# Performance work log

Measured on AMD Instinct MI355X. Metric: run time of the kernel, lower is better.

Reference implementation:

```python
import math
import jax
import jax.numpy as jnp
from jax import lax


D_MODEL = 2048
BATCH = 2
SEQ = 8192
DEPTH = 4

GRID_W = 64
CTX_LEN = 256
RMS_EPS = 1e-6
N_MOD = 6
HEAD_DIM = 128
A_WIDTH = D_MODEL // 2
A_Q_HEADS = A_WIDTH // HEAD_DIM
A_KV_HEADS = max(1, A_Q_HEADS // 4)
A_GROUP = A_Q_HEADS // A_KV_HEADS
WINDOW = 128
BLOCK = 128
ROPE_BASE = 10000.0
NEG_INF = -1e30
B_WIDTH = D_MODEL - A_WIDTH
HY_EMB = 33
HY_BANDS = (HY_EMB - 1) // 2
HY_HIDDEN = 64
HY_FAST_DECAY = 0.3
HY_SLOW_DECAY = 1.5
HY_TARGET = 1e-2
S5_GROUP = 16
S5_GROUPS = D_MODEL // S5_GROUP
S5_STATE = 64
S5_DT_MIN = 1e-3
S5_DT_MAX = 1e-1
D_FF = ((8 * D_MODEL // 3 + 127) // 128) * 128
N_EVEN = (DEPTH + 1) // 2
N_ODD = DEPTH // 2
Q_COLS = A_Q_HEADS * HEAD_DIM
KV_COLS = A_KV_HEADS * HEAD_DIM
HY_COLS = 3 * B_WIDTH
IN_COLS = Q_COLS + 2 * KV_COLS + HY_COLS


def rmsnorm(x, g):
    xf = x.astype(jnp.float32)
    y = xf * lax.rsqrt(jnp.mean(xf * xf, axis=-1, keepdims=True) + RMS_EPS)
    return (y * g.astype(jnp.float32)).astype(x.dtype)


def modulate(x, g, shift, scale):
    return rmsnorm(x, g) * (1.0 + scale) + shift


def dwconv3(u, w, b):
    up = jnp.pad(u, ((0, 0), (1, 1), (0, 0)))
    return up[:, :-2] * w[0] + up[:, 1:-1] * w[1] + up[:, 2:] * w[2] + b


def axial_rope_tables(n):
    rows = n // GRID_W
    row = jnp.broadcast_to(jnp.arange(rows, dtype=jnp.float32)[:, None], (rows, GRID_W)).reshape(-1)
    col = jnp.broadcast_to(jnp.arange(GRID_W, dtype=jnp.float32)[None, :], (rows, GRID_W)).reshape(-1)
    half = HEAD_DIM // 2
    inv_freq = ROPE_BASE ** (-jnp.arange(0, half, 2, dtype=jnp.float32) / half)
    ang = jnp.concatenate([row[:, None] * inv_freq, col[:, None] * inv_freq], axis=-1)
    return jnp.cos(ang), jnp.sin(ang)


def apply_axial_rope(x, cos, sin):
    qd = HEAD_DIM // 4
    c = cos[None, :, None, :]
    s = sin[None, :, None, :]
    cr, cc = c[..., :qd], c[..., qd:]
    sr, sc = s[..., :qd], s[..., qd:]
    x1, x2, x3, x4 = jnp.split(x.astype(jnp.float32), 4, axis=-1)
    out = jnp.concatenate([x1 * cr - x2 * sr, x2 * cr + x1 * sr, x3 * cc - x4 * sc, x4 * cc + x3 * sc], axis=-1)
    return out.astype(x.dtype)


def window_attention(q, k, v, kc, vc, sink):
    bsz, n = q.shape[0], q.shape[1]
    nc = kc.shape[1]
    nb = n // BLOCK
    scale = HEAD_DIM ** -0.5
    qb = q.reshape(bsz, nb, BLOCK, A_KV_HEADS, A_GROUP, HEAD_DIM)
    pad = ((0, 0), (BLOCK, BLOCK), (0, 0), (0, 0))
    kp, vp = jnp.pad(k, pad), jnp.pad(v, pad)

    def band(t):
        return jnp.concatenate([t[:, i * BLOCK:i * BLOCK + n].reshape(bsz, nb, BLOCK, A_KV_HEADS, HEAD_DIM) for i in range(3)], axis=2)

    kb, vb = band(kp), band(vp)
    qi = jnp.arange(BLOCK)[:, None]
    kj = jnp.arange(3 * BLOCK)[None, :]
    kpos = (jnp.arange(nb) * BLOCK - BLOCK)[:, None, None] + kj[None]
    valid = (jnp.abs(kj - BLOCK - qi) <= WINDOW)[None] & (kpos >= 0) & (kpos < n)
    s_band = jnp.einsum('bnqhgd,bnkhd->bnhgqk', qb, kb).astype(jnp.float32) * scale
    s_band = jnp.where(valid[None, :, None, None], s_band, NEG_INF)
    s_ctx = jnp.einsum('bnqhgd,bchd->bnhgqc', qb, kc).astype(jnp.float32) * scale
    s_sink = jnp.broadcast_to(sink.astype(jnp.float32).reshape(A_KV_HEADS, A_GROUP)[None, None, :, :, None, None], s_band.shape[:-1] + (1,))
    p = jax.nn.softmax(jnp.concatenate([s_band, s_ctx, s_sink], axis=-1), axis=-1).astype(v.dtype)
    nk = 3 * BLOCK
    o = jnp.einsum('bnhgqk,bnkhd->bnqhgd', p[..., :nk], vb) + jnp.einsum('bnhgqc,bchd->bnqhgd', p[..., nk:nk + nc], vc)
    return o.reshape(bsz, n, Q_COLS)


def context_attention(qc, kc, vc, sink):
    bsz, nc = qc.shape[0], qc.shape[1]
    scale = HEAD_DIM ** -0.5
    qg = qc.reshape(bsz, nc, A_KV_HEADS, A_GROUP, HEAD_DIM)
    s = jnp.einsum('bqhgd,bkhd->bhgqk', qg, kc).astype(jnp.float32) * scale
    s_sink = jnp.broadcast_to(sink.astype(jnp.float32).reshape(A_KV_HEADS, A_GROUP)[None, :, :, None, None], s.shape[:-1] + (1,))
    p = jax.nn.softmax(jnp.concatenate([s, s_sink], axis=-1), axis=-1).astype(vc.dtype)
    o = jnp.einsum('bhgqk,bkhd->bqhgd', p[..., :nc], vc)
    return o.reshape(bsz, nc, Q_COLS)


def hyena_filter(n, w1, b1, w2, b2, w3, freq):
    f32 = jnp.float32
    t = jnp.linspace(0.0, 1.0, n, dtype=f32)[:, None]
    w = (2.0 * math.pi / n) * jnp.arange(n, dtype=f32)
    bands = jnp.linspace(1e-4, HY_BANDS - 1, HY_BANDS, dtype=f32)
    ang = w[:, None] * bands[None, :]
    z = jnp.concatenate([t, jnp.cos(ang), -jnp.sin(ang)], axis=-1)
    fr = freq.astype(f32)
    hid = jnp.sin(fr * (z @ w1.astype(f32) + b1.astype(f32)))
    hid = jnp.sin(fr * (hid @ w2.astype(f32) + b2.astype(f32)))
    filt = (hid @ w3.astype(f32)).reshape(n, 2, B_WIDTH)
    max_decay = math.log(HY_TARGET) / HY_FAST_DECAY
    min_decay = math.log(HY_TARGET) / HY_SLOW_DECAY
    deltas = jnp.linspace(min_decay, max_decay, B_WIDTH, dtype=f32)
    decay = jnp.exp(-t * jnp.abs(deltas)[None, :])
    filt = filt * decay[:, None, :]
    circ = jnp.concatenate([filt[:, 0], jnp.zeros((1, B_WIDTH), f32), filt[:0:-1, 1]], axis=0)
    return circ / jnp.sum(jnp.abs(circ), axis=0, keepdims=True)


def long_conv(u, circ):
    n = u.shape[1]
    cf = jnp.fft.rfft(circ, n=2 * n, axis=0)
    uf = jnp.fft.rfft(u.astype(jnp.float32), n=2 * n, axis=1)
    return jnp.fft.irfft(uf * cf[None], n=2 * n, axis=1)[:, :n].astype(u.dtype)


def hyena(z, conv_w, conv_b, circ, bias):
    p = dwconv3(z, conv_w, conv_b)
    x0, x1, v = jnp.split(p, 3, axis=-1)
    v = v * x1
    v = long_conv(v, circ) + v * bias
    return v * x0


def conv_ffn(h, w_up, conv_w, conv_b, w_down):
    u = dwconv3(h @ w_up, conv_w, conv_b)
    gate, val = jnp.split(u, 2, axis=-1)
    return (jax.nn.silu(gate) * val) @ w_down


def attn_hyena_mixer(h, hc, w_in, w_out, sink, hy_conv_w, hy_conv_b, f_w1, f_b1, f_w2, f_b2, f_w3, f_freq, hy_bias, ctx_out):
    bsz, n = h.shape[0], h.shape[1]
    nc = hc.shape[1]
    cuts = [Q_COLS, Q_COLS + KV_COLS, Q_COLS + 2 * KV_COLS]
    q, k, v, zb = jnp.split(h @ w_in, cuts, axis=-1)
    cos, sin = axial_rope_tables(n)
    q = apply_axial_rope(q.reshape(bsz, n, A_Q_HEADS, HEAD_DIM), cos, sin)
    k = apply_axial_rope(k.reshape(bsz, n, A_KV_HEADS, HEAD_DIM), cos, sin)
    v = v.reshape(bsz, n, A_KV_HEADS, HEAD_DIM)
    if ctx_out:
        qc, kc, vc, zbc = jnp.split(hc @ w_in, cuts, axis=-1)
    else:
        kc, vc = jnp.split(hc @ w_in[:, Q_COLS:Q_COLS + 2 * KV_COLS], 2, axis=-1)
    kc = kc.reshape(bsz, nc, A_KV_HEADS, HEAD_DIM)
    vc = vc.reshape(bsz, nc, A_KV_HEADS, HEAD_DIM)
    y_a = window_attention(q, k, v, kc, vc, sink)
    y_b = hyena(zb, hy_conv_w, hy_conv_b, hyena_filter(n, f_w1, f_b1, f_w2, f_b2, f_w3, f_freq), hy_bias)
    y = jnp.concatenate([y_a, y_b], axis=-1) @ w_out
    if not ctx_out:
        return y, None
    yc_a = context_attention(qc.reshape(bsz, nc, A_Q_HEADS, HEAD_DIM), kc, vc, sink)
    yc_b = hyena(zbc, hy_conv_w, hy_conv_b, hyena_filter(nc, f_w1, f_b1, f_w2, f_b2, f_w3, f_freq), hy_bias)
    yc = jnp.concatenate([yc_a, yc_b], axis=-1) @ w_out
    return y, yc


def _lin_combine(e1, e2):
    a1, b1 = e1
    a2, b2 = e2
    return a1 * a2, a2 * b1 + b2


def s5_scan(u, lam_bar, b_bar, s0, reverse):
    bu = jnp.einsum('bngj,gpj->bngp', u.astype(jnp.complex64), b_bar)
    if s0 is not None:
        idx = -1 if reverse else 0
        bu = bu.at[:, idx].add(lam_bar * s0)
    a = jnp.broadcast_to(lam_bar, bu.shape)
    _, s = lax.associative_scan(_lin_combine, (a, bu), reverse=reverse, axis=1)
    return s


def s5_mixer(h, hc, lam_re, lam_im, log_step, b_re, b_im, c_re, c_im, d, w_glu, b_glu, ctx_out):
    f32 = jnp.float32
    lam = lax.complex(lam_re.astype(f32), lam_im.astype(f32))
    lam_bar = jnp.exp(lam * jnp.exp(log_step.astype(f32))[..., None])
    b_bar = ((lam_bar - 1.0) / lam)[..., None] * lax.complex(b_re.astype(f32), b_im.astype(f32))
    c_mat = lax.complex(c_re.astype(f32), c_im.astype(f32))
    d_g = d.astype(f32).reshape(S5_GROUPS, S5_GROUP)

    def groups(t):
        return t.astype(f32).reshape(t.shape[0], t.shape[1], S5_GROUPS, S5_GROUP)

    def readout(s, dirn):
        return jnp.real(jnp.einsum('bngp,gjp->bngj', s, c_mat[dirn]))

    def glu(t, ref):
        g = jax.nn.gelu(t.reshape(ref.shape).astype(ref.dtype))
        a, gt = jnp.split(g @ w_glu + b_glu, 2, axis=-1)
        return a * jax.nn.sigmoid(gt)

    u, uc = groups(h), groups(hc)
    y = d_g * u
    yc = d_g * uc if ctx_out else None
    for dirn, rev in ((0, False), (1, True)):
        s_ctx = s5_scan(uc, lam_bar[dirn], b_bar[dirn], None, rev)
        s_end = s_ctx[:, 0] if rev else s_ctx[:, -1]
        y = y + readout(s5_scan(u, lam_bar[dirn], b_bar[dirn], s_end, rev), dirn)
        if ctx_out:
            yc = yc + readout(s_ctx, dirn)
    return glu(y, h), (glu(yc, hc) if ctx_out else None)


def setup_inputs(seed: int = 0) -> dict:
    key = jax.random.key(seed)
    ks = iter(jax.random.split(key, 40))
    f32 = jnp.float32

    def nrm(shape, std):
        return std * jax.random.normal(next(ks), shape, f32)

    D = D_MODEL
# ... rest of the reference not shown
```

## Files before the change

kernel.hip:

```cpp
#include <hip/hip_runtime.h>
#include <cstdio>
#include <cstdint>
namespace pg8 {
#define PG8_LAS __attribute__((address_space(3)))
typedef unsigned short bf16_t;
typedef short bf16x8 __attribute__((ext_vector_type(8)));
typedef float f32x4 __attribute__((ext_vector_type(4)));
typedef unsigned u32x4 __attribute__((ext_vector_type(4)));
typedef unsigned u32x2 __attribute__((ext_vector_type(2)));
constexpr int BM = 256, BK = 64, HALF = 128, HTB = HALF * BK * 2  , STAGE_BYTES = 8 * HTB, NXCD = 8, WGM = 4;

__host__ __device__ __forceinline__ int lds_byte(int r, int c) { const int st = (r >> 4) * 2 + (c >> 5), rr = r & 15, cc = c & 31, ob = rr * 64 + cc * 2; return st * 1024 + (ob ^ (((ob >> 9) & 1) << 5)); }
__host__ __device__ __forceinline__ void stage_rc(int b, int& R, int& C) { const int st = b / 1024, sb = b % 1024, swz = sb ^ (((sb >> 9) & 1) << 5); R = (st >> 1) * 16 + swz / 64; C = (st & 1) * 32 + (swz % 64) / 2; }
__host__ __device__ __forceinline__ int perm32(int rho) { const int n = rho >> 4, i = rho & 15; return 8 * (i >> 2) + 4 * n + (i & 3); }

struct Unit { int pm, pn, kind, nt; const char* a; const char* b; };
struct Gemm { int lda, ldb; };

__host__ __device__ __forceinline__ void tile_map(int wgid, int nM, int nN, int& pm, int& pn, const int wgm = WGM) {
    const int nwg = nM * nN;
    { const int q = nwg / NXCD, r = nwg % NXCD, xcd = wgid % NXCD, off = wgid / NXCD; wgid = (xcd < r ? xcd * (q + 1) : r * (q + 1) + (xcd - r) * q) + off; }
    const int nig = wgm * nN, gid = wgid / nig, fm = gid * wgm, gsz = (nM - fm) < wgm ? (nM - fm) : wgm;
    pm = fm + ((wgid % nig) % gsz); pn = (wgid % nig) / gsz;
}
// ... 187 lines not shown
                    for (int bj = 0; bj < 2; ++bj) { *(f32x4*)(rowp + bj * HALF) = acc[ai][bj][m][0] + bv[bj][0]; *(f32x4*)(rowp + bj * HALF + 4) = acc[ai][bj][m][1] + bv[bj][1]; } }
        } else {
            const int row0 = u.pm * BM + wr * 64 + fr;
#pragma unroll
            for (int ai = 0; ai < 2; ++ai)
#pragma unroll
                for (int m = 0; m < 4; ++m) { bf16_t* rowp = O + (size_t)(row0 + ai * HALF + m * 16) * ldc + col0;
#pragma unroll
                    for (int bj = 0; bj < 2; ++bj) { const f32x4 v0 = acc[ai][bj][m][0] + bv[bj][0], v1 = acc[ai][bj][m][1] + bv[bj][1];
                        u32x4 w; w.x = cvt_pk_bf16(v0[0], v0[1]); w.y = cvt_pk_bf16(v0[2], v0[3]); w.z = cvt_pk_bf16(v1[0], v1[1]); w.w = cvt_pk_bf16(v1[2], v1[3]);
                        *(u32x4*)(rowp + bj * HALF) = w; } }
        }
    }
};
struct OrderSplit {
    int nN, G, c, nt_full, nmain, nchunk, split, ktype, amode, wgm; const char* A; const char* Bt; size_t ta, tb;
    __device__ size_t aoff(int pm, int k0) const { if (!amode) return (size_t)pm * ta + (size_t)k0 * BK * 2; const int cr0 = pm < 64 ? ((pm >> 5) * 512 + (pm & 31) * 16) : (1024 + (pm - 64) * 16); return (size_t)cr0 * 512 + (size_t)k0 * (4 * 1280 * 256 * 2); }
    __device__ void init(const void* A_, const void* Bt_, int N, int K, int lda, int ldb, int split_, int G_, int c_, int amode_ = 0, int wgm_ = WGM) { amode = amode_; wgm = wgm_; nN = N / BM; G = G_; c = c_; nt_full = K / BK; nmain = (NLAT / BM) * nN; ktype = (K == 2048) ? 0 : 1; nchunk = ktype ? 15 : 8; split = split_;
        A = (const char*)A_; Bt = (const char*)Bt_; ta = (size_t)BM * lda * 2; tb = (size_t)BM * ldb * 2; }
    __device__ bool next(int i, Unit& u) const {
        const long L = (long)i * G + c;
        if (L < nmain) { tile_map((int)L, NLAT / BM, nN, u.pm, u.pn, wgm); u.kind = 0; u.nt = nt_full; u.a = A + aoff(u.pm, 0); u.b = Bt + (size_t)u.pn * tb; return true; }
        if (!split) return false;
        const int s = (int)(L - nmain); if (s >= 2 * nN * nchunk) return false;
        const int tile = s / nchunk, chunk = s - tile * nchunk; const int pmc = tile / nN; u.pn = tile - pmc * nN; u.pm = NLAT / BM + pmc; u.kind = 16 + chunk;
        int k0, ntc; if (ktype == 0) { k0 = chunk * 4; ntc = 4; } else if (chunk < 13) { k0 = chunk * 6; ntc = 6; } else { k0 = 78 + (chunk - 13) * 4; ntc = 4; }
        u.nt = ntc; u.a = A + aoff(u.pm, k0); u.b = Bt + (size_t)u.pn * tb + (size_t)k0 * BK * 2; return true;
    }
};
typedef __bf16 bf16x2v_ __attribute__((ext_vector_type(2)));
__device__ __forceinline__ unsigned cvt_pk_c(float lo, float hi) { const f32x2 v = {lo, hi}; const bf16x2v_ b = __builtin_convertvector(v, bf16x2v_); return __builtin_bit_cast(unsigned, b); }
#define DPP0(src, ctrl) __builtin_bit_cast(float, __builtin_amdgcn_update_dpp(0, __builtin_bit_cast(int, (float)(src)), (ctrl), 0xf, 0xf, true))
__device__ __forceinline__ void up_panel(int pm, int& seq0, int& seqlen, int& g0) {
    int p; if (pm < 66) { const int b = pm / 33; p = pm - 33 * b; seq0 = b * SEQ; seqlen = SEQ; } else { const int c = pm - 66; p = c & 1; seq0 = NLAT + (c >> 1) * CTXL; seqlen = CTXL; }
    g0 = seq0 + 254 * p - 1;
}
template <int REP_ = 1> struct EpiUpGlu {
// ... 205 lines not shown
            const unsigned tg = og / nx;
            if (og + 1u == (tg + 1u) * nx) xb_add(&bar[XB_TOPGEN], 1u);
            else XB_SPIN(xb_ld(&bar[XB_TOPGEN]) == tg, bar);
            __builtin_amdgcn_fence(__ATOMIC_ACQUIRE, "agent");
            xb_add(&bar[XB_XGEN(b.x)], 1u);
            asm volatile("s_waitcnt vmcnt(0)" ::: "memory");
        } else {
            XB_SPIN(xb_ld(&bar[XB_XGEN(b.x)]) == gen, bar);
            __builtin_amdgcn_fence(__ATOMIC_ACQUIRE, "agent");
            asm volatile("s_waitcnt vmcnt(0)" ::: "memory");
        }
    }
    __syncthreads();
}

constexpr size_t MiB = 1u << 20;
constexpr size_t WS_CTL = 0, CTL_BYTES = 1 * MiB;
constexpr size_t WS_MOD = 1 * MiB;
constexpr size_t WS_MODP = 2 * MiB;
constexpr size_t WS_TAB = 7 * MiB;
constexpr size_t WS_HID = 8 * MiB;
constexpr size_t WS_LAML = 13 * MiB;
constexpr size_t WS_XC = 14 * MiB;
constexpr size_t WS_FILTC = 18 * MiB;
constexpr size_t WS_FILT = 22 * MiB;
constexpr size_t WS_TT = 150 * MiB;
constexpr size_t WS_WW = 214 * MiB;
constexpr size_t WS_WUP = 246 * MiB;
constexpr size_t WS_WDOWN = 418 * MiB;
constexpr size_t WS_WIN = 504 * MiB;
// ... 21 lines not shown
#pragma unroll
    for (int o = 1; o < 64; o <<= 1) v += __shfl_xor(v, o);
    return v;
}
DI float block_sum(const Frame& F, float v, LAS float* red) {
    v = wave_sum(v);
    __syncthreads();
    if (F.lane == 0) red[F.wave] = v;
    __syncthreads();
    float t = 0.f;
#pragma unroll
    for (int i = 0; i < NWAVES; ++i) t += red[i];
    return t;
}

DI void transpose_item(const Frame& F, const float* W, int K, int N, bf16* WT, int item, int mode) {
    const int nb = N >> 7; const int kb = item / nb, nbk = item - kb * nb; const int k0 = kb * 64, n0 = nbk * 128;
    LAS unsigned short* tile = (LAS unsigned short*)F.lds;
    const int tn = (F.tid & 31) * 4, tk = (F.tid >> 5) * 4;
    const int nd = n0 + tn; int ns = nd;
    if (mode == 2) { const int tile = nd >> 8, pp = nd & 255; ns = ((pp >> 2) & 1) * DFF + 128 * tile + 4 * (pp >> 3); }
    if (mode == 1 && nd < 1280) { const int d = nd & 127, gi = d >> 3, n = (d >> 2) & 1; ns = (nd & ~127) + ((gi < 8) ? 0 : 64) + 32 * n + 4 * (gi & 7); }
    f32x4 v[4];
#pragma unroll
    for (int i = 0; i < 4; ++i) v[i] = *(const f32x4*)(W + (size_t)(k0 + tk + i) * N + ns);
#pragma unroll
    for (int e = 0; e < 4; ++e) { u32x2 w; w.x = pk2(v[0][e], v[1][e]); w.y = pk2(v[2][e], v[3][e]); *(LAS u32x2*)(tile + (tn + e) * 72 + tk) = w; }
    __syncthreads();
#pragma unroll
    for (int i = 0; i < 2; ++i) { const int p = F.tid + 512 * i, n = p >> 3, kc = p & 7;
        const u32x4 w = *(const LAS u32x4*)(tile + n * 72 + kc * 8);
        *(u32x4*)(WT + (size_t)(n0 + n) * K + k0 + kc * 8) = w; }
    __syncthreads();
}
DI void modp_unit(const Frame& F, const Params& P, int u) {
    const int cb = u % 24, lk = u / 24, kc = lk & 7, l = lk >> 3;
    LAS float* sv = (LAS float*)F.lds;
    for (int i = F.tid; i < 768; i += NTHR) { const int r = i >> 8, k = i & 255, kk = kc * 256 + k; const float v = (r < 2) ? P.in[1][r * DM + kk] : P.in[3][kk]; sv[i] = v / (1.0f + expf(-v)); }
    __syncthreads();
    const int j = cb * 512 + F.tid; const float* w = P.in[4] + ((size_t)l * DM + kc * 256) * (NMOD * DM) + j;
    float a0 = 0.f, a1 = 0.f, a2 = 0.f;
#pragma unroll 1
    for (int k0 = 0; k0 < 256; k0 += 32) { float wv[32];
#pragma unroll
        for (int k = 0; k < 32; ++k) wv[k] = __builtin_nontemporal_load(w + (size_t)(k0 + k) * (NMOD * DM));
#pragma unroll
        for (int k = 0; k < 32; ++k) { a0 += sv[k0 + k] * wv[k]; a1 += sv[256 + k0 + k] * wv[k]; a2 += sv[512 + k0 + k] * wv[k]; } }
    float* mp = (float*)(P.ws + WS_MODP) + (size_t)(l * 8 + kc) * 3 * (NMOD * DM) + j;
    mp[0] = a0; mp[NMOD * DM] = a1; mp[2 * NMOD * DM] = a2;
// ... 86 lines not shown
        const float wr_ = pw[((dir * 64 + p) * 17 + pwr) * 2], wi_ = pw[((dir * 64 + p) * 17 + pwr) * 2 + 1];
#pragma unroll
        for (int e = 0; e < 8; ++e) { const float br = bb[((dir * 64 + p) * 16 + jp0 + e) * 2], bi = bb[((dir * 64 + p) * 16 + jp0 + e) * 2 + 1];
            v[e] = (region & 1) ? (wr_ * bi + wi_ * br) : (wr_ * br - wi_ * bi); }
        u32x4 w; w.x = pk2(v[0], v[1]); w.y = pk2(v[2], v[3]); w.z = pk2(v[4], v[5]); w.w = pk2(v[6], v[7]);
        *(u32x4*)(WW + (size_t)row * 256 + k0) = w; }
    __syncthreads();
}
DI void p0_prologue(const Frame& F, const Params& P) {
    constexpr int IT_UP = (DM / 64) * (DFF2 / 128), IT_DOWN = (DFF / 64) * (DM / 128), IT_IN = (DM / 64) * (INCOLS / 128), IT_OUT = (DM / 64) * (DM / 128), IT_GLU = (DM / 64) * (2 * DM / 128);
    constexpr int NT = 4 * (IT_UP + IT_DOWN) + 2 * (IT_IN + IT_OUT + IT_GLU);
    constexpr int N_S5 = 256, N_MODP = 768, N_HID = 264;
    constexpr int TOTAL = N_S5 + N_MODP + N_HID + 1 + NT;
    for (int it = F.bid; it < TOTAL; it += F.G) {
        int r = it;
        if (r < N_S5) { s5_unit(F, P, r); continue; } r -= N_S5;
        if (r < N_MODP) { modp_unit(F, P, r); continue; } r -= N_MODP;
        if (r < N_HID) { hid_unit(F, P, r); continue; } r -= N_HID;
        if (r < 1) { tab_unit(F, P); continue; } r -= 1;
        if (r < 4 * (IT_UP + IT_DOWN)) { const int l = r / (IT_UP + IT_DOWN); r -= l * (IT_UP + IT_DOWN);
            if (r < IT_UP) transpose_item(F, P.in[7] + (size_t)l * DM * DFF2, DM, DFF2, (bf16*)(P.ws + WS_WUP + l * SZ_WUP), r, 2);
            else transpose_item(F, P.in[10] + (size_t)l * DFF * DM, DFF, DM, (bf16*)(P.ws + WS_WDOWN + l * SZ_WDOWN), r - IT_UP, 0);
            continue; }
        r -= 4 * (IT_UP + IT_DOWN);
        { const int j = r / (IT_IN + IT_OUT + IT_GLU); r -= j * (IT_IN + IT_OUT + IT_GLU);
            if (r < IT_IN) transpose_item(F, P.in[11] + (size_t)j * DM * INCOLS, DM, INCOLS, (bf16*)(P.ws + WS_WIN + j * SZ_WIN), r, 1);
            else if (r < IT_IN + IT_OUT) transpose_item(F, P.in[12] + (size_t)j * DM * DM, DM, DM, (bf16*)(P.ws + WS_WOUT + j * SZ_WOUT), r - IT_IN, 0);
            else transpose_item(F, P.in[31] + (size_t)j * DM * 2 * DM, DM, 2 * DM, (bf16*)(P.ws + WS_WGLU + j * SZ_WGLU), r - IT_IN - IT_OUT, 0); }
    }
}
DI void filt_unit(const Frame& F, const Params& P, int u) {
    int l, n, tb, ct; const float* hid; bf16* dst;
// ... 10 lines not shown
        for (int half = 0; half < 2; ++half) { f32x4 v[4];
#pragma unroll
            for (int i = 0; i < 4; ++i) v[i] = *(const f32x4*)(w3 + (size_t)(32 * half + k4 + i) * 2048 + ct * 256 + c4);
#pragma unroll
            for (int e = 0; e < 4; ++e) { u32x2 w; w.x = pk2(v[0][e], v[1][e]); w.y = pk2(v[2][e], v[3][e]); *(LAS u32x2*)(w3t + (c4 + e) * 72 + 32 * half + k4) = w; } } }
    __syncthreads();
    const int r = F.lane & 31, h = F.lane >> 5;
    f32x16 acc[2];
#pragma unroll
    for (int nt = 0; nt < 2; ++nt)
#pragma unroll
        for (int i = 0; i < 16; ++i) acc[nt][i] = 0.f;
#pragma unroll
    for (int s = 0; s < 4; ++s) { const bf16x8 a = *(const LAS bf16x8*)(w3t + (32 * F.wave + r) * 72 + 16 * s + 8 * h);
#pragma unroll
        for (int nt = 0; nt < 2; ++nt) { const bf16x8 bq = *(const LAS bf16x8*)(hsb + (nt * 32 + r) * 72 + 16 * s + 8 * h); acc[nt] = __builtin_amdgcn_mfma_f32_32x32x16_bf16(a, bq, acc[nt], 0, 0, 0); } }
#pragma unroll
    for (int nt = 0; nt < 2; ++nt) { const int t = t0 + nt * 32 + r; const float tt = (float)t / (float)(n - 1);
#pragma unroll
        for (int i = 0; i < 16; ++i) { const int col = ct * 256 + 32 * F.wave + (i & 3) + 8 * (i >> 2) + 4 * h, dir = col >> 10, c = col & 1023;
            const float delta = 3.0701134573253945f + (float)c * (12.280453829301578f / 1023.0f);
            dst[((size_t)(dir * 1024 + c)) * n + t] = (bf16)f2bf(acc[nt][i] * fast_exp(-tt * delta)); } }
    __syncthreads();
}
DI void p1_phase(const Frame& F, const Params& P) {
    for (int u = F.bid; u < 2048 + 64; u += F.G) filt_unit(F, P, u);
    const float* mp = (const float*)(P.ws + WS_MODP); float* mo = (float*)(P.ws + WS_MOD);
    for (int i = F.bid * NTHR + F.tid; i < DEPTH * 3 * NMOD * DM; i += F.G * NTHR) { const int j = i % (NMOD * DM), lr = i / (NMOD * DM), l = lr / 3, r = lr - 3 * l;
        float s = P.in[5][(size_t)l * NMOD * DM + j];
#pragma unroll
        for (int kc = 0; kc < 8; ++kc) s += mp[((size_t)(l * 8 + kc) * 3 + r) * (NMOD * DM) + j];
        mo[i] = s; }
}
typedef short v4i16_t __attribute__((ext_vector_type(4)));
DI s16x4 vtr(const LAS unsigned char* p) { return __builtin_bit_cast(s16x4, __builtin_amdgcn_ds_read_tr16_b64_v4i16((LAS v4i16_t*)p)); }
DI void ld8f(const float* p, float (&v)[8]) { const f32x4 a = *(const f32x4*)p, b = *(const f32x4*)(p + 4); v[0] = a[0]; v[1] = a[1]; v[2] = a[2]; v[3] = a[3]; v[4] = b[0]; v[5] = b[1]; v[6] = b[2]; v[7] = b[3]; }
DI void st8f(float* p, const float (&v)[8]) { *(f32x4*)p = (f32x4){v[0], v[1], v[2], v[3]}; *(f32x4*)(p + 4) = (f32x4){v[4], v[5], v[6], v[7]}; }
// ... 204 lines not shown
    const float c0 = bflo(m.x), c1 = bfhi(m.x), c2 = bflo(m.y), c3 = bfhi(m.y);
    const float l = t > 0 ? bf2f(row[t - 1]) : 0.f; const float r = t + 4 < n ? bf2f(row[t + 4]) : 0.f;
    o[0] = l * w0 + c0 * w1 + c1 * w2 + b; o[1] = c0 * w0 + c1 * w1 + c2 * w2 + b; o[2] = c1 * w0 + c2 * w1 + c3 * w2 + b; o[3] = c2 * w0 + c3 * w1 + r * w2 + b;
}
DI void hyena_unit(const Frame& F0, const Params& P, int je, int c) {
    Frame F = F0; { int t_ = F0.tid; asm volatile("" : "+v"(t_)); F.tid = t_; F.lane = t_ & 63; }
    LAS f32x2* Z = (LAS f32x2*)F.lds;
    LAS float* aux = (LAS float*)(F.lds + AUX_OFF + 8192);
    LAS float* red = aux + 1536;
    const bf16* ZBT = (const bf16*)(P.ws + WS_U + 50 * MiB);
    bf16* YBT = (bf16*)(P.ws + WS_U + 150 * MiB);
    const bf16* filt = (const bf16*)(P.ws + WS_FILT) + (size_t)je * 2 * 1024 * SEQ;
    const bf16* ff = filt + (size_t)c * SEQ; const bf16* fb = filt + (size_t)(1024 + c) * SEQ;
    const float* hw = P.in[14] + (size_t)je * 3 * HYC; const float* hb = P.in[15] + (size_t)je * HYC;
    float l1 = 0.f;
    for (int i = F.tid; i < 16384; i += NTHR) { float v;
        if (i < SEQ) v = bf2f(ff[i]); else if (i == SEQ) v = 0.f; else v = bf2f(fb[16384 - i]);
        l1 += fabsf(v); Z[ZP(i)] = (f32x2){v, 0.f}; }
    l1 = block_sum(F, l1, red);
    fft_fwd(F, Z);
    const float bias = P.in[22][(size_t)je * 1024 + c];
    const float hscale = 1.0f / (l1 * 16384.0f), hadd = bias * (1.0f / 16384.0f);
    f32x2 hs[32];
#pragma unroll
    for (int k = 0; k < 32; ++k) { const f32x2 z = Z[ZP(F.tid + 512 * k)]; hs[k] = (f32x2){z[0] * hscale + hadd, z[1] * hscale}; }
    __syncthreads();
    LAS unsigned short* raw = (LAS unsigned short*)(F.lds + 69632);
    for (int i = F.tid; i < 4096; i += NTHR) { const int rr = i >> 10, piece = i & 1023; const int b = rr & 1, which = rr >> 1;
        *(LAS u32x4*)(raw + rr * SEQ + piece * 8) = *(const u32x4*)(ZBT + (size_t)((which ? 2048 : 1024) + c) * MROWS + b * SEQ + piece * 8); }
    __syncthreads();
    const float wx10 = hw[1024 + c], wx11 = hw[HYC + 1024 + c], wx12 = hw[2 * HYC + 1024 + c], bx1 = hb[1024 + c];
    const float wv0 = hw[2048 + c], wv1 = hw[HYC + 2048 + c], wv2 = hw[2 * HYC + 2048 + c], bv = hb[2048 + c];
    const float wx00 = hw[c], wx01 = hw[HYC + c], wx02 = hw[2 * HYC + c], bx0 = hb[c];
// ... 17 lines not shown
    for (int i = F.tid; i < 2048; i += NTHR) { const int b = i >> 10, piece = i & 1023;
        *(LAS u32x4*)(raw + b * SEQ + piece * 8) = *(const u32x4*)(ZBT + (size_t)c * MROWS + b * SEQ + piece * 8); }
    __syncthreads();
#pragma unroll 1
    for (int k = 0; k < 4; ++k) { const int t = 4 * (k * 512 + F.tid);
        float g0[4], g1[4]; dw3x4(raw, t, SEQ, wx00, wx01, wx02, bx0, g0); dw3x4(raw + SEQ, t, SEQ, wx00, wx01, wx02, bx0, g1);
        const LAS f32x2* zp = Z + ZP(t); const f32x2 z0 = zp[0], z1 = zp[1], z2 = zp[2], z3 = zp[3];
        u32x2 w0_, w1_; w0_.x = pk2(z0[0] * g0[0], z1[0] * g0[1]); w0_.y = pk2(z2[0] * g0[2], z3[0] * g0[3]); w1_.x = pk2(z0[1] * g1[0], z1[1] * g1[1]); w1_.y = pk2(z2[1] * g1[2], z3[1] * g1[3]);
        *(u32x2*)(YBT + (size_t)c * MROWS + t) = w0_; *(u32x2*)(YBT + (size_t)c * MROWS + SEQ + t) = w1_; }
    const bf16* fc = (const bf16*)(P.ws + WS_FILTC) + (size_t)je * 2 * 1024 * CTXL;
    LAS float* hc = aux; LAS float* vvc = aux + 512; LAS float* x0c = aux + 1024;
    __syncthreads();
    { const int i = F.tid; float v;
        if (i >= 255 && i < 511) v = bf2f(fc[(size_t)c * CTXL + (i - 255)]); else if (i < 255) v = bf2f(fc[(size_t)(1024 + c) * CTXL + (255 - i)]); else v = 0.f;
        hc[i] = v; float l1c = block_sum(F, fabsf(v), red);
        const int b = i >> 8, t = i & 255; const bf16* zc = ZBT + NLAT + b * CTXL;
        auto rd = [&](int rowi, int tt) -> float { return (tt >= 0 && tt < CTXL) ? bf2f(zc[(size_t)rowi * MROWS + tt]) : 0.f; };
        const float pv_ = rd(2048 + c, t - 1) * wv0 + rd(2048 + c, t) * wv1 + rd(2048 + c, t + 1) * wv2 + bv;
        const float px1 = rd(1024 + c, t - 1) * wx10 + rd(1024 + c, t) * wx11 + rd(1024 + c, t + 1) * wx12 + bx1;
        const float px0 = rd(c, t - 1) * wx00 + rd(c, t) * wx01 + rd(c, t + 1) * wx02 + bx0;
        vvc[i] = pv_ * px1; x0c[i] = px0;
        __syncthreads();
        { LAS float* part = (LAS float*)F.lds;
            const int t4 = (F.tid & 63) * 4, bb = (F.tid >> 6) & 1, sq = F.tid >> 7;
            float a0 = 0.f, a1 = 0.f, a2 = 0.f, a3 = 0.f;
            int d = t4 - sq * 64 + 255;
            float h1 = hc[d + 1], h2 = hc[d + 2], h3 = hc[d + 3];
#pragma unroll 8
            for (int s = 0; s < 64; ++s) { const float h0 = hc[d - s]; const float v = vvc[bb * 256 + sq * 64 + s];
                a0 += h0 * v; a1 += h1 * v; a2 += h2 * v; a3 += h3 * v; h3 = h2; h2 = h1; h1 = h0; }
            *(LAS f32x4*)(part + (sq * 2 + bb) * 256 + t4) = (f32x4){a0, a1, a2, a3}; }
        __syncthreads();
        { const LAS float* part = (const LAS float*)F.lds;
            float s = (part[(0 * 2 + b) * 256 + t] + part[(1 * 2 + b) * 256 + t]) + (part[(2 * 2 + b) * 256 + t] + part[(3 * 2 + b) * 256 + t]);
            s = s / l1c;
// ... 195 lines not shown
#pragma unroll
                for (int ks = 0; ks < 16; ++ks) { const bf16x8 a = *(const bf16x8*)(TTg + (size_t)(mt * 16 + fr) * 512 + 32 * ks + 8 * fq), bq = *(const bf16x8*)(UAc + (size_t)fr * S5K + 32 * ks + 8 * fq);
                    acc = __builtin_amdgcn_mfma_f32_16x16x32_bf16(a, bq, acc, 0, 0, 0); }
                u32x2 w; w.x = pk2(gelu_tanh(acc[0]), gelu_tanh(acc[1])); w.y = pk2(gelu_tanh(acc[2]), gelu_tanh(acc[3]));
                *(u32x2*)(G2c + (size_t)fr * 256 + mt * 16 + 4 * fq) = w; }
        }
        __syncthreads();
    }
}
constexpr int N_PHASES = 3 + 4 * 8;
#ifndef WGM_C2
#define WGM_C2 8
#endif
#ifndef WGM_E1
#define WGM_E1 4
#endif
#ifndef WGM_O4
#define WGM_O4 4
#endif
#ifndef WGM_C4
#define WGM_C4 4
#endif
#ifndef DUP_MASK_VALUE
#define DUP_MASK_VALUE 0ull
#endif
constexpr unsigned long long DUP_MASK = DUP_MASK_VALUE;
#ifndef DUP_SUB
#define DUP_SUB 0
#endif
typedef const Params __attribute__((address_space(4)))* ParamsK;
// ... 73 lines not shown
        PHASE_BEGIN { LOCALS();
            const float* modl = W_MOD + (size_t)layer * 3 * NMOD * DM; const float* ngl = P.in[6] + (size_t)layer * 4 * DM;
            const float* xl = layer == 0 ? P.in[0] : P.out; const float* xc = layer == 0 ? P.in[2] : W_XC;
            if (DUP_SUB == 4 && layer == 0) row_phase<1>(F, W_Y, W_PART, 8, NROWS_L, xl, xc, (float*)(ws + WS_U), (float*)(ws + WS_U + 140 * MiB), ngl + 1 * DM, modl, 2, true, ngl + 2 * DM, modl, 3, 4, (bf16*)(ws + WS_U + 200 * MiB), nullptr);
            if ((layer & 1) == 0) row_phase<1>(F, W_Y, W_PART, 8, NROWS_L, xl, xc, P.out, W_XC, ngl + 1 * DM, modl, 2, true, ngl + 2 * DM, modl, 3, 4, W_HM, nullptr);
            else row_phase<2>(F, W_U, W_PART, 8, NROWS_L, xl, xc, P.out, W_XC, ngl + 1 * DM, modl, 2, true, ngl + 2 * DM, modl, 3, 4, W_HM, nullptr);
        }
        SEAM();
        PHASE_BEGIN { LOCALS();
            pg8::OrderUp S{F.G, F.bid, LASTL ? 66 : 70, (const char*)W_HM, (const char*)(ws + WS_WUP + layer * SZ_WUP), WGM_C2};
            typedef pg8::EpiUpGlu<(DUP_SUB == 3 && layer == 0) ? 2 : 1> EpiUp; EpiUp E{W_A5, P.in[8] + (size_t)layer * 3 * DFF2, P.in[9] + (size_t)layer * DFF2, (LAS float*)(F.lds + AUX_OFF)};
            pg8::gemm_phase<EpiUp, pg8::OrderUp, true>(F.lds, F.tid, pg8::Gemm{DM, DM}, S, E);
        }
        SEAM();
        PHASE_BEGIN { LOCALS();
            pg8::OrderSplit S; S.init(W_A5, ws + WS_WDOWN + layer * SZ_WDOWN, DM, DFF, DFF, DFF, LASTL ? 0 : 1, F.G, F.bid, 0, WGM_C4);
            pg8::EpiYb E{W_Y, DM, nullptr, W_PART};
            pg8::gemm_phase<pg8::EpiYb, pg8::OrderSplit, true>(F.lds, F.tid, pg8::Gemm{DFF, DFF}, S, E);
        }
        SEAM();
        PHASE_BEGIN { LOCALS();
            const float* modl = W_MOD + (size_t)layer * 3 * NMOD * DM; const float* ngl = P.in[6] + (size_t)layer * 4 * DM;
            row_phase<1>(F, W_Y, W_PART, 15, NROWS_L, P.out, W_XC, P.out, W_XC, ngl + 3 * DM, modl, 5, !LASTL, ngl + 4 * DM, modl + 3 * NMOD * DM, 0, 1, ((layer & 1) == 0) ? nullptr : W_HM, ((layer & 1) == 0) ? W_A5 : nullptr);
        }
        SEAM();
    }
    { constexpr int layer = 1;
        constexpr int jj = layer >> 1; constexpr bool LASTL = (layer == DEPTH - 1); constexpr int NROWS_L = LASTL ? NLAT : MROWS;
        if ((layer & 1) == 0) {
            PHASE_BEGIN { LOCALS();
                pg8::OrderE1 S{F.G, F.bid, (const char*)W_HM, (const char*)(ws + WS_WIN + jj * SZ_WIN)};
// ... 39 lines not shown
        PHASE_BEGIN { LOCALS();
            const float* modl = W_MOD + (size_t)layer * 3 * NMOD * DM; const float* ngl = P.in[6] + (size_t)layer * 4 * DM;
            const float* xl = layer == 0 ? P.in[0] : P.out; const float* xc = layer == 0 ? P.in[2] : W_XC;
            if (DUP_SUB == 4 && layer == 0) row_phase<1>(F, W_Y, W_PART, 8, NROWS_L, xl, xc, (float*)(ws + WS_U), (float*)(ws + WS_U + 140 * MiB), ngl + 1 * DM, modl, 2, true, ngl + 2 * DM, modl, 3, 4, (bf16*)(ws + WS_U + 200 * MiB), nullptr);
            if ((layer & 1) == 0) row_phase<1>(F, W_Y, W_PART, 8, NROWS_L, xl, xc, P.out, W_XC, ngl + 1 * DM, modl, 2, true, ngl + 2 * DM, modl, 3, 4, W_HM, nullptr);
            else row_phase<2>(F, W_U, W_PART, 8, NROWS_L, xl, xc, P.out, W_XC, ngl + 1 * DM, modl, 2, true, ngl + 2 * DM, modl, 3, 4, W_HM, nullptr);
        }
        SEAM();
        PHASE_BEGIN { LOCALS();
            pg8::OrderUp S{F.G, F.bid, LASTL ? 66 : 70, (const char*)W_HM, (const char*)(ws + WS_WUP + layer * SZ_WUP), WGM_C2};
            typedef pg8::EpiUpGlu<(DUP_SUB == 3 && layer == 0) ? 2 : 1> EpiUp; EpiUp E{W_A5, P.in[8] + (size_t)layer * 3 * DFF2, P.in[9] + (size_t)layer * DFF2, (LAS float*)(F.lds + AUX_OFF)};
            pg8::gemm_phase<EpiUp, pg8::OrderUp, true>(F.lds, F.tid, pg8::Gemm{DM, DM}, S, E);
        }
        SEAM();
        PHASE_BEGIN { LOCALS();
            pg8::OrderSplit S; S.init(W_A5, ws + WS_WDOWN + layer * SZ_WDOWN, DM, DFF, DFF, DFF, LASTL ? 0 : 1, F.G, F.bid, 0, WGM_C4);
            pg8::EpiYb E{W_Y, DM, nullptr, W_PART};
            pg8::gemm_phase<pg8::EpiYb, pg8::OrderSplit, true>(F.lds, F.tid, pg8::Gemm{DFF, DFF}, S, E);
        }
        SEAM();
        PHASE_BEGIN { LOCALS();
            const float* modl = W_MOD + (size_t)layer * 3 * NMOD * DM; const float* ngl = P.in[6] + (size_t)layer * 4 * DM;
            row_phase<1>(F, W_Y, W_PART, 15, NROWS_L, P.out, W_XC, P.out, W_XC, ngl + 3 * DM, modl, 5, !LASTL, ngl + 4 * DM, modl + 3 * NMOD * DM, 0, 1, ((layer & 1) == 0) ? nullptr : W_HM, ((layer & 1) == 0) ? W_A5 : nullptr);
        }
        SEAM();
    }
    { constexpr int layer = 2;
        constexpr int jj = layer >> 1; constexpr bool LASTL = (layer == DEPTH - 1); constexpr int NROWS_L = LASTL ? NLAT : MROWS;
        if ((layer & 1) == 0) {
            PHASE_BEGIN { LOCALS();
                pg8::OrderE1 S{F.G, F.bid, (const char*)W_HM, (const char*)(ws + WS_WIN + jj * SZ_WIN)};
// ... 39 lines not shown
        PHASE_BEGIN { LOCALS();
            const float* modl = W_MOD + (size_t)layer * 3 * NMOD * DM; const float* ngl = P.in[6] + (size_t)layer * 4 * DM;
            const float* xl = layer == 0 ? P.in[0] : P.out; const float* xc = layer == 0 ? P.in[2] : W_XC;
            if (DUP_SUB == 4 && layer == 0) row_phase<1>(F, W_Y, W_PART, 8, NROWS_L, xl, xc, (float*)(ws + WS_U), (float*)(ws + WS_U + 140 * MiB), ngl + 1 * DM, modl, 2, true, ngl + 2 * DM, modl, 3, 4, (bf16*)(ws + WS_U + 200 * MiB), nullptr);
            if ((layer & 1) == 0) row_phase<1>(F, W_Y, W_PART, 8, NROWS_L, xl, xc, P.out, W_XC, ngl + 1 * DM, modl, 2, true, ngl + 2 * DM, modl, 3, 4, W_HM, nullptr);
            else row_phase<2>(F, W_U, W_PART, 8, NROWS_L, xl, xc, P.out, W_XC, ngl + 1 * DM, modl, 2, true, ngl + 2 * DM, modl, 3, 4, W_HM, nullptr);
        }
        SEAM();
        PHASE_BEGIN { LOCALS();
            pg8::OrderUp S{F.G, F.bid, LASTL ? 66 : 70, (const char*)W_HM, (const char*)(ws + WS_WUP + layer * SZ_WUP), WGM_C2};
            typedef pg8::EpiUpGlu<(DUP_SUB == 3 && layer == 0) ? 2 : 1> EpiUp; EpiUp E{W_A5, P.in[8] + (size_t)layer * 3 * DFF2, P.in[9] + (size_t)layer * DFF2, (LAS float*)(F.lds + AUX_OFF)};
            pg8::gemm_phase<EpiUp, pg8::OrderUp, true>(F.lds, F.tid, pg8::Gemm{DM, DM}, S, E);
        }
        SEAM();
        PHASE_BEGIN { LOCALS();
            pg8::OrderSplit S; S.init(W_A5, ws + WS_WDOWN + layer * SZ_WDOWN, DM, DFF, DFF, DFF, LASTL ? 0 : 1, F.G, F.bid, 0, WGM_C4);
            pg8::EpiYb E{W_Y, DM, nullptr, W_PART};
            pg8::gemm_phase<pg8::EpiYb, pg8::OrderSplit, true>(F.lds, F.tid, pg8::Gemm{DFF, DFF}, S, E);
        }
        SEAM();
        PHASE_BEGIN { LOCALS();
            const float* modl = W_MOD + (size_t)layer * 3 * NMOD * DM; const float* ngl = P.in[6] + (size_t)layer * 4 * DM;
            row_phase<1>(F, W_Y, W_PART, 15, NROWS_L, P.out, W_XC, P.out, W_XC, ngl + 3 * DM, modl, 5, !LASTL, ngl + 4 * DM, modl + 3 * NMOD * DM, 0, 1, ((layer & 1) == 0) ? nullptr : W_HM, ((layer & 1) == 0) ? W_A5 : nullptr);
        }
        SEAM();
    }
    { constexpr int layer = 3;
        constexpr int jj = layer >> 1; constexpr bool LASTL = (layer == DEPTH - 1); constexpr int NROWS_L = LASTL ? NLAT : MROWS;
        if ((layer & 1) == 0) {
            PHASE_BEGIN { LOCALS();
                pg8::OrderE1 S{F.G, F.bid, (const char*)W_HM, (const char*)(ws + WS_WIN + jj * SZ_WIN)};
// ... 39 lines not shown
        PHASE_BEGIN { LOCALS();
            const float* modl = W_MOD + (size_t)layer * 3 * NMOD * DM; const float* ngl = P.in[6] + (size_t)layer * 4 * DM;
            const float* xl = layer == 0 ? P.in[0] : P.out; const float* xc = layer == 0 ? P.in[2] : W_XC;
            if (DUP_SUB == 4 && layer == 0) row_phase<1>(F, W_Y, W_PART, 8, NROWS_L, xl, xc, (float*)(ws + WS_U), (float*)(ws + WS_U + 140 * MiB), ngl + 1 * DM, modl, 2, true, ngl + 2 * DM, modl, 3, 4, (bf16*)(ws + WS_U + 200 * MiB), nullptr);
            if ((layer & 1) == 0) row_phase<1>(F, W_Y, W_PART, 8, NROWS_L, xl, xc, P.out, W_XC, ngl + 1 * DM, modl, 2, true, ngl + 2 * DM, modl, 3, 4, W_HM, nullptr);
            else row_phase<2>(F, W_U, W_PART, 8, NROWS_L, xl, xc, P.out, W_XC, ngl + 1 * DM, modl, 2, true, ngl + 2 * DM, modl, 3, 4, W_HM, nullptr);
        }
        SEAM();
        PHASE_BEGIN { LOCALS();
            pg8::OrderUp S{F.G, F.bid, LASTL ? 66 : 70, (const char*)W_HM, (const char*)(ws + WS_WUP + layer * SZ_WUP), WGM_C2};
            typedef pg8::EpiUpGlu<(DUP_SUB == 3 && layer == 0) ? 2 : 1> EpiUp; EpiUp E{W_A5, P.in[8] + (size_t)layer * 3 * DFF2, P.in[9] + (size_t)layer * DFF2, (LAS float*)(F.lds + AUX_OFF)};
            pg8::gemm_phase<EpiUp, pg8::OrderUp, true>(F.lds, F.tid, pg8::Gemm{DM, DM}, S, E);
        }
        SEAM();
        PHASE_BEGIN { LOCALS();
            pg8::OrderSplit S; S.init(W_A5, ws + WS_WDOWN + layer * SZ_WDOWN, DM, DFF, DFF, DFF, LASTL ? 0 : 1, F.G, F.bid, 0, WGM_C4);
            pg8::EpiYb E{W_Y, DM, nullptr, W_PART};
            pg8::gemm_phase<pg8::EpiYb, pg8::OrderSplit, true>(F.lds, F.tid, pg8::Gemm{DFF, DFF}, S, E);
        }
        SEAM();
        PHASE_BEGIN { LOCALS();
            const float* modl = W_MOD + (size_t)layer * 3 * NMOD * DM; const float* ngl = P.in[6] + (size_t)layer * 4 * DM;
            row_phase<1>(F, W_Y, W_PART, 15, NROWS_L, P.out, W_XC, P.out, W_XC, ngl + 3 * DM, modl, 5, !LASTL, ngl + 4 * DM, modl + 3 * NMOD * DM, 0, 1, ((layer & 1) == 0) ? nullptr : W_HM, ((layer & 1) == 0) ? W_A5 : nullptr);
        }
        SEAM();
    }
#undef RUNP
#undef SEAM
}

extern "C" void kernel_launch(void* const* d_in, const int* in_sizes, int n_in, void* d_out, int out_size, void* d_ws, size_t ws_size, hipStream_t stream) {
// ... 25 lines not shown
```

Before: 7.733 ms.

## Vectorize filter stores, FFT loads, context conv staging; add reverse tile order knob

The Hyena filter generation epilogue swaps the MFMA operands so each lane owns one output row, then packs bf16 pairs and uses permlane32 swaps to write 16-byte vector stores instead of scattered 2-byte stores. The FFT filter load now reads 8 bf16 at a time with vector loads. The context depthwise conv stages its three input rows into LDS once instead of doing repeated bounds-checked global reads. It also adds default-off knobs (a reversed M-tile order for the down GEMM and DUP_SUB duplication probes), so only the store and load vectorization changes run by default.

```diff
diff --git a/kernel.hip b/kernel.hip
--- a/kernel.hip
+++ b/kernel.hip
@@ -225,13 +225,13 @@
     }
 };
 struct OrderSplit {
-    int nN, G, c, nt_full, nmain, nchunk, split, ktype, amode, wgm; const char* A; const char* Bt; size_t ta, tb;
+    int nN, G, c, nt_full, nmain, nchunk, split, ktype, amode, wgm, rev; const char* A; const char* Bt; size_t ta, tb;
     __device__ size_t aoff(int pm, int k0) const { if (!amode) return (size_t)pm * ta + (size_t)k0 * BK * 2; const int cr0 = pm < 64 ? ((pm >> 5) * 512 + (pm & 31) * 16) : (1024 + (pm - 64) * 16); return (size_t)cr0 * 512 + (size_t)k0 * (4 * 1280 * 256 * 2); }
-    __device__ void init(const void* A_, const void* Bt_, int N, int K, int lda, int ldb, int split_, int G_, int c_, int amode_ = 0, int wgm_ = WGM) { amode = amode_; wgm = wgm_; nN = N / BM; G = G_; c = c_; nt_full = K / BK; nmain = (NLAT / BM) * nN; ktype = (K == 2048) ? 0 : 1; nchunk = ktype ? 15 : 8; split = split_;
+    __device__ void init(const void* A_, const void* Bt_, int N, int K, int lda, int ldb, int split_, int G_, int c_, int amode_ = 0, int wgm_ = WGM, int rev_ = 0) { amode = amode_; wgm = wgm_; rev = rev_; nN = N / BM; G = G_; c = c_; nt_full = K / BK; nmain = (NLAT / BM) * nN; ktype = (K == 2048) ? 0 : 1; nchunk = ktype ? 15 : 8; split = split_;
         A = (const char*)A_; Bt = (const char*)Bt_; ta = (size_t)BM * lda * 2; tb = (size_t)BM * ldb * 2; }
     __device__ bool next(int i, Unit& u) const {
         const long L = (long)i * G + c;
-        if (L < nmain) { tile_map((int)L, NLAT / BM, nN, u.pm, u.pn, wgm); u.kind = 0; u.nt = nt_full; u.a = A + aoff(u.pm, 0); u.b = Bt + (size_t)u.pn * tb; return true; }
+        if (L < nmain) { tile_map((int)L, NLAT / BM, nN, u.pm, u.pn, wgm); if (rev) u.pm = NLAT / BM - 1 - u.pm; u.kind = 0; u.nt = nt_full; u.a = A + aoff(u.pm, 0); u.b = Bt + (size_t)u.pn * tb; return true; }
         if (!split) return false;
         const int s = (int)(L - nmain); if (s >= 2 * nN * nchunk) return false;
         const int tile = s / nchunk, chunk = s - tile * nchunk; const int pmc = tile / nN; u.pn = tile - pmc * nN; u.pm = NLAT / BM + pmc; u.kind = 16 + chunk;
@@ -467,6 +467,11 @@
     __syncthreads();
 }
 
+#ifndef DUP_SUB
+#define DUP_SUB 0
+#endif
+typedef __bf16 bf16x2w_ __attribute__((ext_vector_type(2)));
+DI unsigned cvtpk_c2(float lo, float hi) { const f32x2 v = {lo, hi}; const bf16x2w_ b = __builtin_convertvector(v, bf16x2w_); return __builtin_bit_cast(unsigned, b); }
 constexpr size_t MiB = 1u << 20;
 constexpr size_t WS_CTL = 0, CTL_BYTES = 1 * MiB;
 constexpr size_t WS_MOD = 1 * MiB;
@@ -518,7 +523,7 @@
     return t;
 }
 
-DI void transpose_item(const Frame& F, const float* W, int K, int N, bf16* WT, int item, int mode) {
+DI void transpose_item1(const Frame& F, const float* W, int K, int N, bf16* WT, int item, int mode) {
     const int nb = N >> 7; const int kb = item / nb, nbk = item - kb * nb; const int k0 = kb * 64, n0 = nbk * 128;
     LAS unsigned short* tile = (LAS unsigned short*)F.lds;
     const int tn = (F.tid & 31) * 4, tk = (F.tid >> 5) * 4;
@@ -537,6 +542,7 @@
         *(u32x4*)(WT + (size_t)(n0 + n) * K + k0 + kc * 8) = w; }
     __syncthreads();
 }
+DI void transpose_item(const Frame& F, const float* W, int K, int N, bf16* WT, int item, int mode) { transpose_item1(F, W, K, N, WT, item, mode); if (DUP_SUB == 9) transpose_item1(F, W, K, N, WT, item, mode); }
 DI void modp_unit(const Frame& F, const Params& P, int u) {
     const int cb = u % 24, lk = u / 24, kc = lk & 7, l = lk >> 3;
     LAS float* sv = (LAS float*)F.lds;
@@ -653,8 +659,8 @@
     constexpr int TOTAL = N_S5 + N_MODP + N_HID + 1 + NT;
     for (int it = F.bid; it < TOTAL; it += F.G) {
         int r = it;
-        if (r < N_S5) { s5_unit(F, P, r); continue; } r -= N_S5;
-        if (r < N_MODP) { modp_unit(F, P, r); continue; } r -= N_MODP;
+        if (r < N_S5) { s5_unit(F, P, r); if (DUP_SUB == 7) s5_unit(F, P, r); continue; } r -= N_S5;
+        if (r < N_MODP) { modp_unit(F, P, r); if (DUP_SUB == 8) modp_unit(F, P, r); continue; } r -= N_MODP;
         if (r < N_HID) { hid_unit(F, P, r); continue; } r -= N_HID;
         if (r < 1) { tab_unit(F, P); continue; } r -= 1;
         if (r < 4 * (IT_UP + IT_DOWN)) { const int l = r / (IT_UP + IT_DOWN); r -= l * (IT_UP + IT_DOWN);
@@ -695,13 +701,24 @@
 #pragma unroll
     for (int s = 0; s < 4; ++s) { const bf16x8 a = *(const LAS bf16x8*)(w3t + (32 * F.wave + r) * 72 + 16 * s + 8 * h);
 #pragma unroll
-        for (int nt = 0; nt < 2; ++nt) { const bf16x8 bq = *(const LAS bf16x8*)(hsb + (nt * 32 + r) * 72 + 16 * s + 8 * h); acc[nt] = __builtin_amdgcn_mfma_f32_32x32x16_bf16(a, bq, acc[nt], 0, 0, 0); } }
-#pragma unroll
-    for (int nt = 0; nt < 2; ++nt) { const int t = t0 + nt * 32 + r; const float tt = (float)t / (float)(n - 1);
-#pragma unroll
-        for (int i = 0; i < 16; ++i) { const int col = ct * 256 + 32 * F.wave + (i & 3) + 8 * (i >> 2) + 4 * h, dir = col >> 10, c = col & 1023;
-            const float delta = 3.0701134573253945f + (float)c * (12.280453829301578f / 1023.0f);
-            dst[((size_t)(dir * 1024 + c)) * n + t] = (bf16)f2bf(acc[nt][i] * fast_exp(-tt * delta)); } }
+        for (int nt = 0; nt < 2; ++nt) { const bf16x8 bq = *(const LAS bf16x8*)(hsb + (nt * 32 + r) * 72 + 16 * s + 8 * h); acc[nt] = __builtin_amdgcn_mfma_f32_32x32x16_bf16(bq, a, acc[nt], 0, 0, 0); } }
+    const int col = ct * 256 + 32 * F.wave + r, dir = col >> 10, c = col & 1023;
+    const float delta = 3.0701134573253945f + (float)c * (12.280453829301578f / 1023.0f);
+    bf16* drow = dst + ((size_t)(dir * 1024 + c)) * n + t0;
+    const float tsc = -delta / (float)(n - 1);
+#pragma unroll
+    for (int nt = 0; nt < 2; ++nt)
+#pragma unroll
+        for (int kp = 0; kp < 4; kp += 2) {
+            unsigned g[2][2];
+#pragma unroll
+            for (int q = 0; q < 2; ++q) { float v[4];
+#pragma unroll
+                for (int e = 0; e < 4; ++e) { const int t = t0 + nt * 32 + 8 * (kp + q) + 4 * h + e; v[e] = acc[nt][4 * (kp + q) + e] * fast_exp((float)t * tsc); }
+                g[q][0] = cvtpk_c2(v[0], v[1]); g[q][1] = cvtpk_c2(v[2], v[3]); }
+            const auto rx = __builtin_amdgcn_permlane32_swap(g[0][0], g[1][0], false, false);
+            const auto ry = __builtin_amdgcn_permlane32_swap(g[0][1], g[1][1], false, false);
+            *(u32x4*)(drow + nt * 32 + 8 * kp + (h ? 8 : 0)) = (u32x4){rx[0], ry[0], rx[1], ry[1]}; }
     __syncthreads();
 }
 DI void p1_phase(const Frame& F, const Params& P) {
@@ -936,9 +953,21 @@
     const bf16* ff = filt + (size_t)c * SEQ; const bf16* fb = filt + (size_t)(1024 + c) * SEQ;
     const float* hw = P.in[14] + (size_t)je * 3 * HYC; const float* hb = P.in[15] + (size_t)je * HYC;
     float l1 = 0.f;
-    for (int i = F.tid; i < 16384; i += NTHR) { float v;
-        if (i < SEQ) v = bf2f(ff[i]); else if (i == SEQ) v = 0.f; else v = bf2f(fb[16384 - i]);
-        l1 += fabsf(v); Z[ZP(i)] = (f32x2){v, 0.f}; }
+    {
+        u32x4 wf[2], wb[2];
+#pragma unroll
+        for (int q = 0; q < 2; ++q) { const int pc = F.tid + 512 * q; wf[q] = *(const u32x4*)(ff + 8 * pc); wb[q] = *(const u32x4*)(fb + 8184 - 8 * pc); }
+#pragma unroll
+        for (int q = 0; q < 2; ++q) { const int pc = F.tid + 512 * q; float v[8];
+            v[0] = bflo(wf[q].x); v[1] = bfhi(wf[q].x); v[2] = bflo(wf[q].y); v[3] = bfhi(wf[q].y); v[4] = bflo(wf[q].z); v[5] = bfhi(wf[q].z); v[6] = bflo(wf[q].w); v[7] = bfhi(wf[q].w);
+            LAS f32x2* zp = Z + ZP(8 * pc);
+#pragma unroll
+            for (int e = 0; e < 8; ++e) { l1 += fabsf(v[e]); zp[e] = (f32x2){v[e], 0.f}; }
+            v[0] = bflo(wb[q].x); v[1] = bfhi(wb[q].x); v[2] = bflo(wb[q].y); v[3] = bfhi(wb[q].y); v[4] = bflo(wb[q].z); v[5] = bfhi(wb[q].z); v[6] = bflo(wb[q].w); v[7] = bfhi(wb[q].w);
+#pragma unroll
+            for (int e = 0; e < 8; ++e) { const int i = 8193 + 8 * pc + e; if (i < 16384) { l1 += fabsf(v[7 - e]); Z[ZP(i)] = (f32x2){v[7 - e], 0.f}; } } }
+        if (F.tid == 0) Z[ZP(SEQ)] = (f32x2){0.f, 0.f};
+    }
     l1 = block_sum(F, l1, red);
     fft_fwd(F, Z);
     const float bias = P.in[22][(size_t)je * 1024 + c];
@@ -986,11 +1015,19 @@
     { const int i = F.tid; float v;
         if (i >= 255 && i < 511) v = bf2f(fc[(size_t)c * CTXL + (i - 255)]); else if (i < 255) v = bf2f(fc[(size_t)(1024 + c) * CTXL + (255 - i)]); else v = 0.f;
         hc[i] = v; float l1c = block_sum(F, fabsf(v), red);
-        const int b = i >> 8, t = i & 255; const bf16* zc = ZBT + NLAT + b * CTXL;
-        auto rd = [&](int rowi, int tt) -> float { return (tt >= 0 && tt < CTXL) ? bf2f(zc[(size_t)rowi * MROWS + tt]) : 0.f; };
-        const float pv_ = rd(2048 + c, t - 1) * wv0 + rd(2048 + c, t) * wv1 + rd(2048 + c, t + 1) * wv2 + bv;
-        const float px1 = rd(1024 + c, t - 1) * wx10 + rd(1024 + c, t) * wx11 + rd(1024 + c, t + 1) * wx12 + bx1;
-        const float px0 = rd(c, t - 1) * wx00 + rd(c, t) * wx01 + rd(c, t + 1) * wx02 + bx0;
+        const int b = i >> 8, t = i & 255;
+        LAS unsigned short* crow = (LAS unsigned short*)(F.lds + 16384);
+        if (i < 192) { const int rw = i >> 5, pc = i & 31; const int bb2 = rw / 3, which = rw - 3 * bb2;
+            const u32x4 w = *(const u32x4*)(ZBT + (size_t)(which * 1024 + c) * MROWS + NLAT + bb2 * CTXL + pc * 8);
+            LAS unsigned short* d = crow + rw * 272 + 1 + pc * 8;
+            d[0] = (unsigned short)(w.x & 0xffff); d[1] = (unsigned short)(w.x >> 16); d[2] = (unsigned short)(w.y & 0xffff); d[3] = (unsigned short)(w.y >> 16);
+            d[4] = (unsigned short)(w.z & 0xffff); d[5] = (unsigned short)(w.z >> 16); d[6] = (unsigned short)(w.w & 0xffff); d[7] = (unsigned short)(w.w >> 16); }
+        else if (i < 204) { const int k = i - 192; crow[(k >> 1) * 272 + ((k & 1) ? 257 : 0)] = 0; }
+        __syncthreads();
+        auto rd = [&](int which, int tt) -> float { return bf2f(crow[(3 * b + which) * 272 + 1 + tt]); };
+        const float pv_ = rd(2, t - 1) * wv0 + rd(2, t) * wv1 + rd(2, t + 1) * wv2 + bv;
+        const float px1 = rd(1, t - 1) * wx10 + rd(1, t) * wx11 + rd(1, t + 1) * wx12 + bx1;
+        const float px0 = rd(0, t - 1) * wx00 + rd(0, t) * wx01 + rd(0, t + 1) * wx02 + bx0;
         vvc[i] = pv_ * px1; x0c[i] = px0;
         __syncthreads();
         { LAS float* part = (LAS float*)F.lds;
@@ -1216,6 +1253,9 @@
 #endif
 #ifndef WGM_E1
 #define WGM_E1 4
+#endif
+#ifndef REV_C4
+#define REV_C4 0
 #endif
 #ifndef WGM_O4
 #define WGM_O4 4
@@ -1319,7 +1359,7 @@
         }
         SEAM();
         PHASE_BEGIN { LOCALS();
-            pg8::OrderSplit S; S.init(W_A5, ws + WS_WDOWN + layer * SZ_WDOWN, DM, DFF, DFF, DFF, LASTL ? 0 : 1, F.G, F.bid, 0, WGM_C4);
+            pg8::OrderSplit S; S.init(W_A5, ws + WS_WDOWN + layer * SZ_WDOWN, DM, DFF, DFF, DFF, LASTL ? 0 : 1, F.G, F.bid, 0, WGM_C4, REV_C4);
             pg8::EpiYb E{W_Y, DM, nullptr, W_PART};
             pg8::gemm_phase<pg8::EpiYb, pg8::OrderSplit, true>(F.lds, F.tid, pg8::Gemm{DFF, DFF}, S, E);
         }
@@ -1389,7 +1429,7 @@
         }
         SEAM();
         PHASE_BEGIN { LOCALS();
-            pg8::OrderSplit S; S.init(W_A5, ws + WS_WDOWN + layer * SZ_WDOWN, DM, DFF, DFF, DFF, LASTL ? 0 : 1, F.G, F.bid, 0, WGM_C4);
+            pg8::OrderSplit S; S.init(W_A5, ws + WS_WDOWN + layer * SZ_WDOWN, DM, DFF, DFF, DFF, LASTL ? 0 : 1, F.G, F.bid, 0, WGM_C4, REV_C4);
             pg8::EpiYb E{W_Y, DM, nullptr, W_PART};
             pg8::gemm_phase<pg8::EpiYb, pg8::OrderSplit, true>(F.lds, F.tid, pg8::Gemm{DFF, DFF}, S, E);
         }
@@ -1459,7 +1499,7 @@
         }
         SEAM();
         PHASE_BEGIN { LOCALS();
-            pg8::OrderSplit S; S.init(W_A5, ws + WS_WDOWN + layer * SZ_WDOWN, DM, DFF, DFF, DFF, LASTL ? 0 : 1, F.G, F.bid, 0, WGM_C4);
+            pg8::OrderSplit S; S.init(W_A5, ws + WS_WDOWN + layer * SZ_WDOWN, DM, DFF, DFF, DFF, LASTL ? 0 : 1, F.G, F.bid, 0, WGM_C4, REV_C4);
             pg8::EpiYb E{W_Y, DM, nullptr, W_PART};
             pg8::gemm_phase<pg8::EpiYb, pg8::OrderSplit, true>(F.lds, F.tid, pg8::Gemm{DFF, DFF}, S, E);
         }
@@ -1529,7 +1569,7 @@
         }
         SEAM();
         PHASE_BEGIN { LOCALS();
-            pg8::OrderSplit S; S.init(W_A5, ws + WS_WDOWN + layer * SZ_WDOWN, DM, DFF, DFF, DFF, LASTL ? 0 : 1, F.G, F.bid, 0, WGM_C4);
+            pg8::OrderSplit S; S.init(W_A5, ws + WS_WDOWN + layer * SZ_WDOWN, DM, DFF, DFF, DFF, LASTL ? 0 : 1, F.G, F.bid, 0, WGM_C4, REV_C4);
             pg8::EpiYb E{W_Y, DM, nullptr, W_PART};
             pg8::gemm_phase<pg8::EpiYb, pg8::OrderSplit, true>(F.lds, F.tid, pg8::Gemm{DFF, DFF}, S, E);
         }
```

After: 7.644 ms. No clear change (-1.2%).
